# Kernel tuning notes

Hardware: AMD Instinct MI355X
Metric: run time of the kernel (lower is better)

Reference implementation:

```python
"""Hybrid decoder trunk: DEPTH layers, each a single pre-RMSNorm mixer sub-layer with
parallel head groups (Hymba-style).

One combined input projection produces [u_ssm | gate_ssm | q | k | v | gate_ret].
Head group A is an S5-style complex-diagonal state-space layer (16-channel groups,
each driving a 64-dim complex state, ZOH discretisation, associative scan, Re(C s)+D u,
then GELU + sigmoid-GLU). Head group B is RetNet retention in chunkwise-recurrent form
(rotary positions, multi-scale per-head decay, per-head RMS group norm). Each branch
is rescaled by a learned vector and multiplied by its own SiLU gate, the branch outputs
are concatenated over head groups and mapped back by one output projection, then added
to the residual stream. A final RMSNorm follows the last layer.

Inputs:  x (BATCH, SEQ, D_MODEL) float32 plus per-layer stacked parameters.
Output:  (BATCH, SEQ, D_MODEL).
"""
import math
import jax, jax.numpy as jnp
from jax import lax

D_MODEL = 4096
BATCH = 4
SEQ = 2048
DEPTH = 2

D_SSM = D_MODEL // 2
D_RET = D_MODEL // 2
D_MIX = D_SSM + D_RET
SSM_GROUP = 16
N_SSM_GROUPS = D_SSM // SSM_GROUP
SSM_STATE = 64
RET_HEADS = 8
RET_HEAD_DIM = D_RET // RET_HEADS
RET_CHUNK = 128
ROPE_BASE = 10000.0
EPS = 1e-6
DT_MIN = 0.001
DT_MAX = 0.1
D_IN_PROJ = 2 * D_SSM + 4 * D_RET


def rmsnorm(x, w):
    xf = x.astype(jnp.float32)
    y = xf * lax.rsqrt(jnp.mean(xf * xf, axis=-1, keepdims=True) + EPS)
    return (y * w.astype(jnp.float32)).astype(x.dtype)


def s5_mixer(u, lam_re, lam_im, b_re, b_im, c_re, c_im, d_skip, log_dt, w_glu, b_glu):
    """u: (B, L, D_SSM) -> (B, L, D_SSM), causal complex-diagonal SSM + GLU."""
    f32 = jnp.float32
    bsz, seq, _ = u.shape
    ug = u.astype(f32).reshape(bsz, seq, N_SSM_GROUPS, SSM_GROUP)
    lr = lam_re.astype(f32)
    li = lam_im.astype(f32)
    dt = jnp.exp(log_dt.astype(f32))[:, None]
    mag = jnp.exp(lr * dt)
    ab_re = mag * jnp.cos(li * dt)
    ab_im = mag * jnp.sin(li * dt)
    num_re = ab_re - 1.0
    num_im = ab_im
    den = lr * lr + li * li
    co_re = (num_re * lr + num_im * li) / den
    co_im = (num_im * lr - num_re * li) / den
    br = b_re.astype(f32)
    bi = b_im.astype(f32)
    bb_re = co_re[..., None] * br - co_im[..., None] * bi
    bb_im = co_re[..., None] * bi + co_im[..., None] * br
    bu_re = jnp.einsum('blgh,gnh->blgn', ug, bb_re)
    bu_im = jnp.einsum('blgh,gnh->blgn', ug, bb_im)
    a_re = jnp.broadcast_to(ab_re, (1, seq) + ab_re.shape)
    a_im = jnp.broadcast_to(ab_im, (1, seq) + ab_im.shape)

    def combine(e1, e2):
        a1r, a1i, b1r, b1i = e1
        a2r, a2i, b2r, b2i = e2
        return (a2r * a1r - a2i * a1i,
                a2r * a1i + a2i * a1r,
                a2r * b1r - a2i * b1i + b2r,
                a2r * b1i + a2i * b1r + b2i)

    _, _, s_re, s_im = lax.associative_scan(combine, (a_re, a_im, bu_re, bu_im), axis=1)
    y = (jnp.einsum('blgn,ghn->blgh', s_re, c_re.astype(f32))
         - jnp.einsum('blgn,ghn->blgh', s_im, c_im.astype(f32))
         + d_skip.astype(f32).reshape(N_SSM_GROUPS, SSM_GROUP) * ug)
    y = jax.nn.gelu(y.reshape(bsz, seq, D_SSM))
    y = y * jax.nn.sigmoid(y @ w_glu.astype(f32) + b_glu.astype(f32))
    return y


def rope(t, cos, sin):
    half = t.shape[-1] // 2
    t1, t2 = t[..., :half], t[..., half:]
    return jnp.concatenate([t1 * cos - t2 * sin, t2 * cos + t1 * sin], axis=-1)


def retention_mixer(q, k, v):
    """q,k,v: (B, L, D_RET) -> (B, L, D_RET), chunkwise-recurrent retention."""
    f32 = jnp.float32
    bsz, seq, _ = q.shape
    nc = seq // RET_CHUNK

    def heads(t):
        return t.astype(f32).reshape(bsz, seq, RET_HEADS, RET_HEAD_DIM).transpose(0, 2, 1, 3)

    q, k, v = heads(q), heads(k), heads(v)
    pos = jnp.arange(seq, dtype=f32)
    inv_freq = ROPE_BASE ** (-jnp.arange(0, RET_HEAD_DIM, 2, dtype=f32) / RET_HEAD_DIM)
    ang = pos[:, None] * inv_freq[None, :]
    cos, sin = jnp.cos(ang), jnp.sin(ang)
    q = rope(q, cos, sin)
    k = rope(k, cos, sin) * (RET_HEAD_DIM ** -0.5)
    log_gamma = jnp.log1p(-jnp.power(2.0, -5.0 - jnp.arange(RET_HEADS, dtype=f32)))

    qc = q.reshape(bsz, RET_HEADS, nc, RET_CHUNK, RET_HEAD_DIM)
    kc = k.reshape(bsz, RET_HEADS, nc, RET_CHUNK, RET_HEAD_DIM)
    vc = v.reshape(bsz, RET_HEADS, nc, RET_CHUNK, RET_HEAD_DIM)
    idx = jnp.arange(RET_CHUNK, dtype=f32)
    rel = idx[:, None] - idx[None, :]
    causal = rel >= 0
    decay_in = jnp.where(causal[None],
                         jnp.exp(jnp.where(causal, rel, 0.0)[None] * log_gamma[:, None, None]),
                         0.0)
    scores = jnp.einsum('bhnid,bhnjd->bhnij', qc, kc) * decay_in[None, :, None]
    out_intra = jnp.einsum('bhnij,bhnje->bhnie', scores, vc)
    zeta = jnp.exp((RET_CHUNK - 1.0 - idx)[None, :] * log_gamma[:, None])
    u_chunk = jnp.einsum('bhnjd,bhnje,hj->bhnde', kc, vc, zeta)
    gamma_c = jnp.exp(RET_CHUNK * log_gamma)

    def step(r, u_i):
        return r * gamma_c[None, :, None, None] + u_i, r

    r0 = jnp.zeros((bsz, RET_HEADS, RET_HEAD_DIM, RET_HEAD_DIM), f32)
    _, r_prev = lax.scan(step, r0, jnp.moveaxis(u_chunk, 2, 0))
    xi = jnp.exp((idx + 1.0)[None, :] * log_gamma[:, None])
    out_cross = jnp.einsum('bhnid,nbhde->bhnie', qc, r_prev) * xi[None, :, None, :, None]
    out = (out_intra + out_cross).reshape(bsz, RET_HEADS, seq, RET_HEAD_DIM)
    out = out * lax.rsqrt(jnp.mean(out * out, axis=-1, keepdims=True) + EPS)
    return out.transpose(0, 2, 1, 3).reshape(bsz, seq, D_RET)


def hybrid_layer(x, norm_w, w_in, lam_re, lam_im, b_re, b_im, c_re, c_im, d_skip,
                 log_dt, w_glu, b_glu, ssm_norm_w, ret_norm_w, w_out):
    f32 = jnp.float32
    h = rmsnorm(x, norm_w)
    proj = h @ w_in
    o1 = D_SSM
    o2 = o1 + D_SSM
    o3 = o2 + D_RET
    o4 = o3 + D_RET
    o5 = o4 + D_RET
    u, g_ssm, q, k, v, g_ret = (proj[..., :o1], proj[..., o1:o2], proj[..., o2:o3],
                                proj[..., o3:o4], proj[..., o4:o5], proj[..., o5:])
    y_ssm = s5_mixer(u, lam_re, lam_im, b_re, b_im, c_re, c_im, d_skip, log_dt, w_glu, b_glu)
    y_ssm = rmsnorm(y_ssm, ssm_norm_w) * jax.nn.silu(g_ssm.astype(f32))
    y_ret = retention_mixer(q, k, v) * ret_norm_w.astype(f32) * jax.nn.silu(g_ret.astype(f32))
    y = jnp.concatenate([y_ssm, y_ret], axis=-1).astype(x.dtype)
    return x + y @ w_out


def setup_inputs(seed: int = 0) -> dict:
    key = jax.random.key(seed)
    ks = jax.random.split(key, 20)
    f32 = jnp.float32
    G, N, H = N_SSM_GROUPS, SSM_STATE, SSM_GROUP
    x = jax.random.normal(ks[0], (BATCH, SEQ, D_MODEL), f32)
    norm_w = 1.0 + 0.02 * jax.random.normal(ks[1], (DEPTH, D_MODEL), f32)
    w_in = jax.random.normal(ks[2], (DEPTH, D_MODEL, D_IN_PROJ), f32) * (D_MODEL ** -0.5)
    ssm_lambda_re = -0.5 + 0.01 * jax.random.normal(ks[3], (DEPTH, G, N), f32)
    ssm_lambda_im = (jnp.pi * jnp.arange(N, dtype=f32))[None, None, :] \
        + 0.01 * jax.random.normal(ks[4], (DEPTH, G, N), f32)
    ssm_b_re = jax.random.normal(ks[5], (DEPTH, G, N, H), f32) * ((2.0 * H) ** -0.5)
    ssm_b_im = jax.random.normal(ks[6], (DEPTH, G, N, H), f32) * ((2.0 * H) ** -0.5)
    ssm_c_re = jax.random.normal(ks[7], (DEPTH, G, H, N), f32) * (0.5 ** 0.5)
    ssm_c_im = jax.random.normal(ks[8], (DEPTH, G, H, N), f32) * (0.5 ** 0.5)
    ssm_d = jax.random.normal(ks[9], (DEPTH, D_SSM), f32)
    ssm_log_dt = jax.random.uniform(ks[10], (DEPTH, G), f32,
                                    minval=math.log(DT_MIN), maxval=math.log(DT_MAX))
    ssm_w_glu = jax.random.normal(ks[11], (DEPTH, D_SSM, D_SSM), f32) * (D_SSM ** -0.5)
    ssm_b_glu = 0.01 * jax.random.normal(ks[12], (DEPTH, D_SSM), f32)
    ssm_norm_w = 1.0 + 0.02 * jax.random.normal(ks[13], (DEPTH, D_SSM), f32)
    ret_norm_w = 1.0 + 0.02 * jax.random.normal(ks[14], (DEPTH, D_RET), f32)
    w_out = jax.random.normal(ks[15], (DEPTH, D_MIX, D_MODEL), f32) * (D_MIX ** -0.5)
    final_norm_w = 1.0 + 0.02 * jax.random.normal(ks[16], (D_MODEL,), f32)
    return {"x": x, "norm_w": norm_w, "w_in": w_in,
            "ssm_lambda_re": ssm_lambda_re, "ssm_lambda_im": ssm_lambda_im,
            "ssm_b_re": ssm_b_re, "ssm_b_im": ssm_b_im,
            "ssm_c_re": ssm_c_re, "ssm_c_im": ssm_c_im,
            "ssm_d": ssm_d, "ssm_log_dt": ssm_log_dt,
            "ssm_w_glu": ssm_w_glu, "ssm_b_glu": ssm_b_glu,
            "ssm_norm_w": ssm_norm_w, "ret_norm_w": ret_norm_w,
            "w_out": w_out, "final_norm_w": final_norm_w}


def reference(x, norm_w, w_in, ssm_lambda_re, ssm_lambda_im, ssm_b_re, ssm_b_im,
              ssm_c_re, ssm_c_im, ssm_d, ssm_log_dt, ssm_w_glu, ssm_b_glu,
              ssm_norm_w, ret_norm_w, w_out, final_norm_w):
    h = x
    for layer in range(DEPTH):
        h = hybrid_layer(h, norm_w[layer], w_in[layer],
                         ssm_lambda_re[layer], ssm_lambda_im[layer],
                         ssm_b_re[layer], ssm_b_im[layer],
                         ssm_c_re[layer], ssm_c_im[layer],
                         ssm_d[layer], ssm_log_dt[layer],
                         ssm_w_glu[layer], ssm_b_glu[layer],
                         ssm_norm_w[layer], ret_norm_w[layer], w_out[layer])
    return rmsnorm(h, final_norm_w)
```

## Files before the change

### kernel.hip

```cpp
#include <hip/hip_runtime.h>
#include <hip/hip_cooperative_groups.h>
#include <cstdio>
#include <cstdint>
namespace cg = cooperative_groups;

#ifndef FAST_SSM
#define FAST_SSM 1
#endif
#ifndef FAST_RET
#define FAST_RET 1
#endif

#ifndef ONE_LAUNCH
#define ONE_LAUNCH 1
#endif

#define LAS __attribute__((address_space(3)))
typedef unsigned short bf16_t;
typedef short bf16x8 __attribute__((ext_vector_type(8)));
typedef float f32x4 __attribute__((ext_vector_type(4)));
typedef float f32x2 __attribute__((ext_vector_type(2)));
typedef unsigned u32x4 __attribute__((ext_vector_type(4)));
typedef unsigned u32x2 __attribute__((ext_vector_type(2)));

// ... 198 lines not shown
}
using pg8::Unit;
typedef f32x4 Acc[2][2][4][2];

struct EpiInProj {
    static constexpr bool PERM = true, AFTER_DRAIN = false, MIDK = false;
    const LAS float* rs; bf16_t *a2u, *gs, *q, *k, *gr; const float* rope;
    __device__ __forceinline__ void operator()(const Acc& acc, const Unit& u, int wr, int wc, int fr, int fq) const {
        asm volatile("" : "+v"(fr), "+v"(fq));
        const int type = u.pn >> 3, colt = (u.pn & 7) << 8, c8 = wc * 32 + 8 * fq;
#pragma unroll
        for (int ai = 0; ai < 2; ++ai)
#pragma unroll
            for (int m = 0; m < 4; ++m) {
                const int lr = wr * 64 + fr + ai * 128 + m * 16, r = u.pm * 256 + lr; const float s = rs[lr];
                f32x4 v[2][2];
#pragma unroll
                for (int bj = 0; bj < 2; ++bj)
#pragma unroll
                    for (int n = 0; n < 2; ++n) v[bj][n] = acc[ai][bj][m][n] * s;
                if (type == 0) {
#pragma unroll
                    for (int bj = 0; bj < 2; ++bj) { const int col = colt + bj * 128 + c8;
                        u32x4 w; w.x = cvt_pk_bf16(v[bj][0][0], v[bj][0][1]); w.y = cvt_pk_bf16(v[bj][0][2], v[bj][0][3]); w.z = cvt_pk_bf16(v[bj][1][0], v[bj][1][1]); w.w = cvt_pk_bf16(v[bj][1][2], v[bj][1][3]);
                        *(u32x4*)(a2u + ((size_t)((col >> 4) * 512 + (r >> 4)) * A2LD + (r & 15) * 16 + (col & 15))) = w; }
                } else if (type == 1 || type == 4) {
                    bf16_t* dst = (type == 1 ? gs : gr) + (size_t)r * 2048 + colt + c8;
#pragma unroll
                    for (int bj = 0; bj < 2; ++bj) {
                        u32x4 w; w.x = cvt_pk_bf16(silu_f(v[bj][0][0]), silu_f(v[bj][0][1])); w.y = cvt_pk_bf16(silu_f(v[bj][0][2]), silu_f(v[bj][0][3]));
                        w.z = cvt_pk_bf16(silu_f(v[bj][1][0]), silu_f(v[bj][1][1])); w.w = cvt_pk_bf16(silu_f(v[bj][1][2]), silu_f(v[bj][1][3]));
                        *(u32x4*)(dst + bj * 128) = w; }
                } else {
                    const float sc = (type == 3) ? 0.0625f : 1.f;
                    const f32x4* cs = (const f32x4*)(rope + ((size_t)(r & 2047) * 128 + c8) * 2);
                    float o1[8], o2[8];
#pragma unroll
                    for (int jj = 0; jj < 4; ++jj) { const f32x4 t = cs[jj];
                        const float a0 = v[0][jj >> 1][(jj & 1) * 2], b0 = v[1][jj >> 1][(jj & 1) * 2], a1 = v[0][jj >> 1][(jj & 1) * 2 + 1], b1 = v[1][jj >> 1][(jj & 1) * 2 + 1];
                        o1[2 * jj] = (a0 * t[0] - b0 * t[1]) * sc; o2[2 * jj] = (b0 * t[0] + a0 * t[1]) * sc;
                        o1[2 * jj + 1] = (a1 * t[2] - b1 * t[3]) * sc; o2[2 * jj + 1] = (b1 * t[2] + a1 * t[3]) * sc; }
                    bf16_t* dst = (type == 2 ? q : k) + (size_t)r * 2048 + colt + c8;
                    u32x4 w; w.x = cvt_pk_bf16(o1[0], o1[1]); w.y = cvt_pk_bf16(o1[2], o1[3]); w.z = cvt_pk_bf16(o1[4], o1[5]); w.w = cvt_pk_bf16(o1[6], o1[7]);
                    *(u32x4*)dst = w;
                    w.x = cvt_pk_bf16(o2[0], o2[1]); w.y = cvt_pk_bf16(o2[2], o2[3]); w.z = cvt_pk_bf16(o2[4], o2[5]); w.w = cvt_pk_bf16(o2[6], o2[7]);
                    *(u32x4*)(dst + 128) = w;
                }
                asm volatile("" ::: "memory");
            }
    }
};
struct EpiVT {
    static constexpr bool PERM = true, AFTER_DRAIN = false, MIDK = false;
    const LAS float* rs; bf16_t* vt;
    __device__ __forceinline__ void operator()(const Acc& acc, const Unit& u, int wr, int wc, int fr, int fq) const {
        asm volatile("" : "+v"(fr), "+v"(fq));
        f32x4 sv[2][2];
#pragma unroll
        for (int bj = 0; bj < 2; ++bj)
#pragma unroll
            for (int n = 0; n < 2; ++n) sv[bj][n] = *(const LAS f32x4*)(rs + bj * 128 + wc * 32 + 8 * fq + 4 * n);
#pragma unroll
        for (int ai = 0; ai < 2; ++ai)
#pragma unroll
            for (int m = 0; m < 4; ++m) { bf16_t* dst = vt + (size_t)(u.pm * 256 + wr * 64 + fr + ai * 128 + m * 16) * MTOK + u.pn * 256 + wc * 32 + 8 * fq;
#pragma unroll
                for (int bj = 0; bj < 2; ++bj) { const f32x4 a = acc[ai][bj][m][0] * sv[bj][0], b = acc[ai][bj][m][1] * sv[bj][1];
// ... 113 lines not shown
typedef const __attribute__((address_space(4))) Args* ArgsP;
struct Frame {
    LAS unsigned char* lds; int tid, lane, wave, vcu, G, bid; unsigned char* ws;
};

__device__ __forceinline__ void transpose_item(const float* W, int K, int N, bf16_t* WT, const float* ks0, const float* ks1, int ksplit, int remap, int item, int lane) {
    const int nblk = N / 64, kb = item / nblk, nb = item % nblk, k0 = 64 * kb, nq = lane & 15, kq = lane >> 4; int n0 = 64 * nb;
    const float* wp = W + (size_t)(k0 + 16 * kq) * N + n0 + 4 * nq;
    f32x4 v[16];
#pragma unroll
    for (int i = 0; i < 16; ++i) v[i] = *(const f32x4*)(wp + (size_t)i * N);
    if (ks0) { const float* ks = ((k0 < ksplit) ? ks0 + k0 : ks1 + (k0 - ksplit)) + 16 * kq;
#pragma unroll
        for (int i = 0; i < 4; ++i) { const f32x4 sc = *(const f32x4*)(ks + 4 * i);
#pragma unroll
            for (int j = 0; j < 4; ++j) v[4 * i + j] = v[4 * i + j] * sc[j]; } }
    if (remap) { if (n0 >= 10240) n0 -= 2048; else if (n0 >= 8192) n0 += 2048; }
#pragma unroll
    for (int c = 0; c < 4; ++c) { bf16_t* dst = WT + (size_t)(n0 + 4 * nq + c) * K + k0 + 16 * kq;
        u32x4 o0, o1;
        o0.x = pk2(v[0][c], v[1][c]); o0.y = pk2(v[2][c], v[3][c]); o0.z = pk2(v[4][c], v[5][c]); o0.w = pk2(v[6][c], v[7][c]);
        o1.x = pk2(v[8][c], v[9][c]); o1.y = pk2(v[10][c], v[11][c]); o1.z = pk2(v[12][c], v[13][c]); o1.w = pk2(v[14][c], v[15][c]);
        *(u32x4*)dst = o0; *(u32x4*)(dst + 8) = o1; }
}

__device__ __forceinline__ void ssm_mats_item(const Frame& F, ArgsP a, int l, int g) {
    const int lg = l * NG + g, tid = F.tid;
    LAS float* apr = (LAS float*)F.lds;
    LAS float* api = apr + 17 * 64;
    LAS float* bbr = api + 17 * 64;
    LAS float* bbi = bbr + 1024;
    LAS float* crs = bbi + 1024;
    LAS float* cis = crs + 1024;
    LAS float* Kt = cis + 1024;
    const float dtf = expf(a->in[I_LOGDT][lg]);
    for (int e = tid; e < 17 * 64; e += 512) { const int tau = e >> 6, n = e & 63; const float lr = a->in[I_LRE][lg * 64 + n], li = a->in[I_LIM][lg * 64 + n];
        float c, s; cis_d((double)li * (double)dtf * tau, c, s); const float mag = expf(lr * dtf * (float)tau); apr[e] = mag * c; api[e] = mag * s; }
    for (int e = tid; e < 1024; e += 512) { crs[e] = a->in[I_CRE][(size_t)lg * 1024 + e]; cis[e] = a->in[I_CIM][(size_t)lg * 1024 + e]; }
    __syncthreads();
    for (int e = tid; e < 1024; e += 512) { const int n = e >> 4; const float lr = a->in[I_LRE][lg * 64 + n], li = a->in[I_LIM][lg * 64 + n];
        const float nr = apr[64 + n] - 1.f, ni = api[64 + n], den = lr * lr + li * li, cor = (nr * lr + ni * li) / den, coi = (ni * lr - nr * li) / den;
        const float br = a->in[I_BRE][(size_t)lg * 1024 + e], bi = a->in[I_BIM][(size_t)lg * 1024 + e];
        bbr[e] = cor * br - coi * bi; bbi[e] = cor * bi + coi * br; }
    if (tid < 64) ((float2*)(F.ws + WS_A16))[lg * 64 + tid] = make_float2(apr[16 * 64 + tid], api[16 * 64 + tid]);
    __syncthreads();
    { const int tau = tid >> 5, hp = (tid >> 1) & 15, h0 = (tid & 1) * 8; float sum[8];
#pragma unroll
      for (int j = 0; j < 8; ++j) sum[j] = 0.f;
      for (int n = 0; n < 64; ++n) { const float cr = crs[hp * 64 + n], ci = cis[hp * 64 + n], ar = apr[tau * 64 + n], ai = api[tau * 64 + n], pr = cr * ar - ci * ai, pi = cr * ai + ci * ar;
          const f32x4 b0 = *(const LAS f32x4*)(bbr + n * 16 + h0), b1 = *(const LAS f32x4*)(bbr + n * 16 + h0 + 4), d0 = *(const LAS f32x4*)(bbi + n * 16 + h0), d1 = *(const LAS f32x4*)(bbi + n * 16 + h0 + 4);
#pragma unroll
          for (int j = 0; j < 4; ++j) { sum[j] += pr * b0[j] - pi * d0[j]; sum[4 + j] += pr * b1[j] - pi * d1[j]; } }
#pragma unroll
      for (int j = 0; j < 8; ++j) Kt[(tau << 8) + (hp << 4) + h0 + j] = sum[j]; }
    __syncthreads();
    bf16_t* bt2 = (bf16_t*)(F.ws + WS_BT2) + (size_t)lg * 256 * A2LD;
    for (int e = tid; e < 256 * A2LD / 8; e += 512) { const int row = e / 48, c0 = (e % 48) * 8, t = row >> 4, hp = row & 15; float v[8];
        if (c0 < 256) { const int j = c0 >> 4, h0 = c0 & 15;
#pragma unroll
            for (int i = 0; i < 8; ++i) v[i] = (t >= j) ? Kt[((t - j) << 8) + (hp << 4) + h0 + i] : 0.f;
        } else { const int nn = c0 - 256;
#pragma unroll
            for (int i = 0; i < 8; ++i) { const int n = (nn + i) & 63; const float cr = crs[hp * 64 + n], ci = cis[hp * 64 + n], ar = apr[(t + 1) * 64 + n], ai = api[(t + 1) * 64 + n];
                v[i] = (nn < 64) ? (cr * ar - ci * ai) : -(cr * ai + ci * ar); } }
        u32x4 w; w.x = pk2(v[0], v[1]); w.y = pk2(v[2], v[3]); w.z = pk2(v[4], v[5]); w.w = pk2(v[6], v[7]);
        *(u32x4*)(bt2 + (size_t)row * A2LD + c0) = w; }
    bf16_t* pm = (bf16_t*)(F.ws + WS_PM) + (size_t)lg * 256 * 256;
    for (int e = tid; e < 256 * 256 / 8; e += 512) { const int row = e >> 5, c0 = (e & 31) * 8; float v[8];
        if (row < 128) { const int n = row & 63, im = row >> 6, j = c0 >> 4, h0 = c0 & 15; const float ar = apr[(15 - j) * 64 + n], ai = api[(15 - j) * 64 + n];
#pragma unroll
            for (int i = 0; i < 8; ++i) { const float br = bbr[n * 16 + h0 + i], bi = bbi[n * 16 + h0 + i]; v[i] = im ? (ar * bi + ai * br) : (ar * br - ai * bi); }
        } else {
#pragma unroll
            for (int i = 0; i < 8; ++i) v[i] = 0.f; }
        u32x4 w; w.x = pk2(v[0], v[1]); w.y = pk2(v[2], v[3]); w.z = pk2(v[4], v[5]); w.w = pk2(v[6], v[7]);
        *(u32x4*)(pm + (size_t)row * 256 + c0) = w; }
    __syncthreads();
}

__device__ __forceinline__ void p0_prologue(const Frame& F, ArgsP a) {
    for (int it = F.vcu; it < DEPTH * NG; it += F.G) ssm_mats_item(F, a, it / NG, it % NG);
    { float2* rope = (float2*)(F.ws + WS_ROPE);
      for (int e = F.vcu * 512 + F.tid; e < SEQ * 128; e += F.G * 512) { const int pos = e >> 7, i = e & 127;
          const double inv = (double)expf(-(float)(2 * i) * (9.210340371976184f / 256.0f)); float c, s; cis_d((double)pos * inv, c, s); rope[e] = make_float2(c, s); } }
    const int gw = F.vcu * 8 + F.wave, NGW = F.G * 8;
    for (int m = gw; m < MTOK; m += NGW) {
        const f32x4* xr = (const f32x4*)(a->in[I_X] + (size_t)m * DM) + F.lane; float ss = 0.f; f32x4 v[16];
#pragma unroll
        for (int j = 0; j < 16; ++j) { v[j] = xr[64 * j]; ss += (v[j][0] * v[j][0] + v[j][1] * v[j][1]) + (v[j][2] * v[j][2] + v[j][3] * v[j][3]); }
        ss = wave_sum(ss);
        u32x2* o = (u32x2*)((bf16_t*)(F.ws + WS_XB) + (size_t)m * DM) + F.lane;
#pragma unroll
        for (int j = 0; j < 16; ++j) { u32x2 w; w.x = pk2(v[j][0], v[j][1]); w.y = pk2(v[j][2], v[j][3]); o[64 * j] = w; }
        ((float*)(F.ws + WS_SSQX))[(size_t)m * 64 + F.lane] = (F.lane == 0) ? ss : 0.f;
    }
    constexpr int I_IN = (DM / 64) * (NPROJ / 64), I_GLU = (DS / 64) * (DS / 64), I_OUT = (DM / 64) * (DM / 64), I_L = I_IN + I_GLU + I_OUT;
    for (int it = gw; it < DEPTH * I_L; it += NGW) {
        const int l = it / I_L; int r = it % I_L;
        if (r < I_IN) { transpose_item(a->in[I_WIN] + (size_t)l * DM * NPROJ, DM, NPROJ, (bf16_t*)(F.ws + WS_WTIN) + (size_t)l * NPROJ * DM, a->in[I_NORMW] + l * DM, a->in[I_NORMW] + l * DM, 1 << 30, 1, r, F.lane); continue; } r -= I_IN;
        if (r < I_GLU) { transpose_item(a->in[I_WGLU] + (size_t)l * DS * DS, DS, DS, (bf16_t*)(F.ws + WS_WTGLU) + (size_t)l * DS * DS, nullptr, nullptr, 1 << 30, 0, r, F.lane); continue; } r -= I_GLU;
        transpose_item(a->in[I_WOUT] + (size_t)l * DM * DM, DM, DM, (bf16_t*)(F.ws + WS_WTOUT) + (size_t)l * DM * DM, a->in[I_SNW] + l * DS, a->in[I_RNW] + l * DR, DS, 0, r, F.lane);
    }
}

__device__ __forceinline__ void stash_rstd(const Frame& F, const float* slots, int nslot, int panel, float inv_dim) {
    __syncthreads();
    if (F.tid < 256) { const f32x4* p = (const f32x4*)(slots + (size_t)(panel * 256 + F.tid) * nslot); float s = 0.f;
        for (int j = 0; j < nslot / 4; ++j) { const f32x4 t = p[j]; s += (t[0] + t[1]) + (t[2] + t[3]); }
        ((LAS float*)(F.lds + STASH_OFF))[F.tid] = __builtin_amdgcn_rsqf(s * inv_dim + EPS); }
    __syncthreads();
}

__device__ __forceinline__ void p1_inproj(const Frame& F, int l) {
    const bf16_t* xb = (const bf16_t*)(F.ws + WS_XB); const bf16_t* wt = (const bf16_t*)(F.ws + WS_WTIN) + (size_t)l * NPROJ * DM;
    const LAS float* rs = (const LAS float*)(F.lds + STASH_OFF);
    { pg8::StaticOrder S; S.init(MTOK, 10240, F.G, F.bid); Unit u0; S.next(0, u0);
      stash_rstd(F, (const float*)(F.ws + WS_SSQX), 64, u0.pm, 1.f / DM);
      pg8::Gemm g{xb, wt, DM, DM, DM, -1};
      EpiInProj E{rs, (bf16_t*)(F.ws + WS_A2U), (bf16_t*)(F.ws + WS_GS), (bf16_t*)(F.ws + WS_Q), (bf16_t*)(F.ws + WS_K), (bf16_t*)(F.ws + WS_GR), (const float*)(F.ws + WS_ROPE)};
      pg8::gemm_phase<EpiInProj, pg8::StaticOrder, true, true>(F.lds, g, S, E, F.tid); }
    { pg8::StaticOrder S; S.init(DR, MTOK, F.G, F.bid); Unit u0; S.next(0, u0);
      stash_rstd(F, (const float*)(F.ws + WS_SSQX), 64, u0.pn, 1.f / DM);
      pg8::Gemm g{wt + (size_t)10240 * DM, xb, DM, DM, DM, -1};
      EpiVT E{rs, (bf16_t*)(F.ws + WS_VT)};
      pg8::gemm_phase<EpiVT, pg8::StaticOrder, true, true>(F.lds, g, S, E, F.tid); }
}

__device__ __forceinline__ void p2_ssm(const Frame& F, ArgsP a, int l) {
    for (int it = F.vcu; it < NG * 2; it += F.G) {
        const int g = it >> 1, bp = it & 1, lg = l * NG + g;
// ... 43 lines not shown
            { const bf16_t* qp = qg + (tokq + wr * 32 + l31) * DR + h * 256 + 8 * hh;
#pragma unroll
              for (int s = 0; s < 16; ++s) qf[s] = *(const bf16x8*)(qp + 16 * s); }
            f32x16 oacc[4];
#pragma unroll
            for (int db = 0; db < 4; ++db)
#pragma unroll
                for (int r = 0; r < 16; ++r) oacc[db][r] = 0.f;
#define RT_DMA(kt_, bf_) do { const char* kb_ = (const char*)(kg + ((size_t)(b * SEQ + (kt_) * 64) * DR + h * 256)) + koff; const char* vb_ = (const char*)(vtg + ((size_t)(h * 256) * MTOK + b * SEQ + (kt_) * 64)) + voff; \
            _Pragma("unroll") for (int i_ = 0; i_ < 4; ++i_) __builtin_amdgcn_global_load_lds((const unsigned*)(kb_ + i_ * 65536), (LAS unsigned*)(lds + RT_K0 + (bf_) * 32768 + (w + 8 * i_) * 1024), 16, 0, 0); \
            _Pragma("unroll") for (int i_ = 0; i_ < 4; ++i_) __builtin_amdgcn_global_load_lds((const unsigned*)(vb_ + i_ * 1048576), (LAS unsigned*)(lds + RT_V0 + (bf_) * 32768 + (w + 8 * i_) * 1024), 16, 0, 0); } while (0)
            RT_DMA(0, 0);
            asm volatile("s_waitcnt vmcnt(0)" ::: "memory"); RT_BAR();
            for (int kt = 0; kt < ntile; ++kt) {
                const int bf = kt & 1;
                if (kt + 1 < ntile) RT_DMA(kt + 1, bf ^ 1);
                int lo_ = lane; asm volatile("" : "+v"(lo_));
                const int l31 = lo_ & 31, hh = lo_ >> 5, x15 = l31 & 15, m4 = ((l31 >> 1) & 7) << 4, lane = lo_;
                f32x16 st;
#pragma unroll
                for (int r = 0; r < 16; ++r) st[r] = 0.f;
                { const LAS unsigned char* kb = lds + RT_K0 + bf * 32768 + (32 * wc + l31) * 512;
#define RT_KRD(dst, s0) do { _Pragma("unroll") for (int j_ = 0; j_ < 4; ++j_) dst[j_] = *(const LAS bf16x8*)(kb + ((((2 * ((s0) + j_)) | hh) ^ x15) << 4)); } while (0)
#define RT_KMM(src, s0) do { _Pragma("unroll") for (int j_ = 0; j_ < 4; ++j_) st = __builtin_amdgcn_mfma_f32_32x32x16_bf16(src[j_], qf[(s0) + j_], st, 0, 0, 0); } while (0)
                  bf16x8 ka[4], kc[4];
                  RT_KRD(ka, 0); __builtin_amdgcn_sched_barrier(0);
                  RT_KRD(kc, 4); RT_KMM(ka, 0); __builtin_amdgcn_sched_barrier(0);
                  RT_KRD(ka, 8); RT_KMM(kc, 4); __builtin_amdgcn_sched_barrier(0);
                  RT_KRD(kc, 12); RT_KMM(ka, 8); __builtin_amdgcn_sched_barrier(0);
                  RT_KMM(kc, 12); __builtin_amdgcn_sched_barrier(0);
#undef RT_KRD
#undef RT_KMM
                }
                { const int nb = (2 * qi - kt) * 64 - 32 * wc - 4 * hh;
                  const bool diag = kt >= 2 * qi; const int lim = wr * 32 + l31 + nb;
                  unsigned pk[8];
#pragma unroll
                  for (int i = 0; i < 8; ++i) { const int r0 = 2 * i, r1 = 2 * i + 1, o0 = (r0 & 3) + 8 * (r0 >> 2), o1 = (r1 & 3) + 8 * (r1 >> 2);
                      float v0 = st[r0] * __builtin_amdgcn_exp2f((float)(nb - o0) * lg2), v1 = st[r1] * __builtin_amdgcn_exp2f((float)(nb - o1) * lg2);
                      if (diag) { v0 = (o0 <= lim) ? v0 : 0.f; v1 = (o1 <= lim) ? v1 : 0.f; }
                      pk[i] = cvt_pk_bf16(v0, v1); }
                  LAS unsigned char* pw = lds + RT_P + ((wr * 2 + wc) * 2) * 1024 + lane * 16;
                  *(LAS u32x4*)pw = (u32x4){pk[0], pk[1], pk[2], pk[3]}; *(LAS u32x4*)(pw + 1024) = (u32x4){pk[4], pk[5], pk[6], pk[7]}; }
                RT_BAR();
                { bf16x8 pf[2][2];
#pragma unroll
                  for (int kb2 = 0; kb2 < 2; ++kb2)
#pragma unroll
                      for (int s = 0; s < 2; ++s) pf[kb2][s] = *(const LAS bf16x8*)(lds + RT_P + ((wr * 2 + kb2) * 2 + s) * 1024 + lane * 16);
                  const LAS unsigned char* vb = lds + RT_V0 + bf * 32768 + (128 * wc + l31) * 128 + 8 * hh;
#define RT_VRD(dst, db) do { _Pragma("unroll") for (int j_ = 0; j_ < 4; ++j_) { const int v_ = 4 * (j_ >> 1) + 2 * (j_ & 1); \
                      const u32x2 lo_ = *(const LAS u32x2*)(vb + (db) * 4096 + ((v_ << 4) ^ m4)), hi_ = *(const LAS u32x2*)(vb + (db) * 4096 + (((v_ + 1) << 4) ^ m4)); \
                      dst[j_] = (u32x4){lo_.x, lo_.y, hi_.x, hi_.y}; } } while (0)
#define RT_VMM(src, db) do { _Pragma("unroll") for (int j_ = 0; j_ < 4; ++j_) oacc[db] = __builtin_amdgcn_mfma_f32_32x32x16_bf16(pf[j_ >> 1][j_ & 1], __builtin_bit_cast(bf16x8, src[j_]), oacc[db], 0, 0, 0); } while (0)
                  u32x4 va[4], vc[4];
                  RT_VRD(va, 0); __builtin_amdgcn_sched_barrier(0);
                  RT_VRD(vc, 1); RT_VMM(va, 0); __builtin_amdgcn_sched_barrier(0);
                  RT_VRD(va, 2); RT_VMM(vc, 1); __builtin_amdgcn_sched_barrier(0);
                  RT_VRD(vc, 3); RT_VMM(va, 2); __builtin_amdgcn_sched_barrier(0);
                  RT_VMM(vc, 3); __builtin_amdgcn_sched_barrier(0);
#undef RT_VRD
#undef RT_VMM
                }
                asm volatile("s_waitcnt vmcnt(0)" ::: "memory"); RT_BAR();
            }
            int le_ = tid; asm volatile("" : "+v"(le_));
            const int tide = le_, l31e = le_ & 31, hhe = (le_ >> 5) & 1;
            float ssr[16];
#pragma unroll
            for (int r = 0; r < 16; ++r) { const float rf = __builtin_amdgcn_exp2f((float)(wr * 32 + 4 * hhe + (r & 3) + 8 * (r >> 2)) * lg2); float s2 = 0.f;
#pragma unroll
                for (int db = 0; db < 4; ++db) { const float o = oacc[db][r] * rf; oacc[db][r] = o; s2 += o * o; }
                s2 = xor_add<1>(s2); s2 = xor_add<2>(s2); s2 = xor_add<4>(s2); s2 = xor_add<8>(s2); s2 = xor_add<16>(s2); ssr[r] = s2; }
            if (l31e == 0) {
#pragma unroll
                for (int i = 0; i < 4; ++i) *(LAS f32x4*)(lds + RT_RED + w * 128 + hhe * 64 + i * 16) = (f32x4){ssr[4 * i], ssr[4 * i + 1], ssr[4 * i + 2], ssr[4 * i + 3]}; }
            RT_BAR();
#pragma unroll
            for (int i = 0; i < 4; ++i) { const f32x4 t = *(const LAS f32x4*)(lds + RT_RED + (w ^ 4) * 128 + hhe * 64 + i * 16);
#pragma unroll
                for (int j = 0; j < 4; ++j) ssr[4 * i + j] = __builtin_amdgcn_rsqf((ssr[4 * i + j] + t[j]) * (1.f / 256.f) + EPS); }
#pragma unroll
            for (int r = 0; r < 16; ++r) { LAS unsigned char* ow = lds + (wr * 32 + 4 * hhe + (r & 3) + 8 * (r >> 2)) * RT_OLD + (128 * wc + l31e) * 2;
#pragma unroll
                for (int db = 0; db < 4; ++db) *(LAS unsigned short*)(ow + db * 64) = (unsigned short)f2bf(oacc[db][r] * ssr[r]); }
            RT_BAR();
#pragma unroll
            for (int i = 0; i < 8; ++i) { const int idx = i * 512 + tide, row = idx >> 5, ch = idx & 31; const size_t tok = tokq + row;
                const u32x4 o = *(const LAS u32x4*)(lds + row * RT_OLD + ch * 16), gv = *(const u32x4*)(grg + tok * DR + h * 256 + ch * 8);
                u32x4 y;
                y.x = cvt_pk_bf16(bf2f(o.x & 0xffffu) * bf2f(gv.x & 0xffffu), bf2f(o.x >> 16) * bf2f(gv.x >> 16)); y.y = cvt_pk_bf16(bf2f(o.y & 0xffffu) * bf2f(gv.y & 0xffffu), bf2f(o.y >> 16) * bf2f(gv.y >> 16));
                y.z = cvt_pk_bf16(bf2f(o.z & 0xffffu) * bf2f(gv.z & 0xffffu), bf2f(o.z >> 16) * bf2f(gv.z >> 16)); y.w = cvt_pk_bf16(bf2f(o.w & 0xffffu) * bf2f(gv.w & 0xffffu), bf2f(o.w >> 16) * bf2f(gv.w >> 16));
                *(u32x4*)(ycat + tok * DM + DS + h * 256 + ch * 8) = y; }
            asm volatile("s_waitcnt vmcnt(0)" ::: "memory"); RT_BAR();
#undef RT_DMA
        }
    }
}

__device__ __forceinline__ void p3_glu(const Frame& F, ArgsP a, int l) {
    pg8::StaticOrder S; S.init(MTOK, DS, F.G, F.bid);
    pg8::Gemm g{(const bf16_t*)(F.ws + WS_YG), (const bf16_t*)(F.ws + WS_WTGLU) + (size_t)l * DS * DS, DS, DS, DS, -1};
    EpiGlu E{(const bf16_t*)(F.ws + WS_YG), (const bf16_t*)(F.ws + WS_GS), a->in[I_BGLU] + (size_t)l * DS, (bf16_t*)(F.ws + WS_YCAT), (float*)(F.ws + WS_SSQ2)};
    pg8::gemm_phase<EpiGlu, pg8::StaticOrder, true, true>(F.lds, g, S, E, F.tid);
}
// ... 18 lines not shown
}

constexpr int NPH = 2 + 4 * DEPTH;
__global__ void __launch_bounds__(512, 2) mk_fwd(Args args) {
    extern __shared__ __attribute__((aligned(16))) unsigned char lds_raw[];
    cg::grid_group grid = cg::this_grid();
    Frame F; F.lds = (LAS unsigned char*)lds_raw; F.G = gridDim.x;
    const int wave0 = __builtin_amdgcn_readfirstlane((int)threadIdx.x >> 6);
    for (int ph = args.ph_lo; ph < args.ph_hi; ++ph) {
        ArgsP ap = (ArgsP)__builtin_amdgcn_kernarg_segment_ptr(); asm volatile("" : "+s"(ap));
        { unsigned m_ = ~0u; asm volatile("" : "+s"(m_)); int t_ = wave0 * 64 + (int)__builtin_amdgcn_mbcnt_hi(m_, __builtin_amdgcn_mbcnt_lo(m_, 0u)); asm volatile("" : "+v"(t_)); F.tid = t_; F.lane = t_ & 63; F.wave = wave0;
          int b_ = blockIdx.x; asm volatile("" : "+s"(b_)); F.bid = b_; F.vcu = (F.G % 8 == 0) ? (b_ % 8) * (F.G / 8) + b_ / 8 : b_;
          size_t z_ = 0; asm volatile("" : "+s"(z_)); F.ws = ap->ws + z_; }
#ifndef PHMASK
#define PHMASK 127
#endif
        if (ph == 0) { if (PHMASK & 1) p0_prologue(F, ap); }
        else if (ph == NPH - 1) { if (PHMASK & 32) p5_final(F, ap); }
        else { const int l = (ph - 1) >> 2, s = (ph - 1) & 3;
            if (s == 0) { if (PHMASK & 2) p1_inproj(F, l); }
            else if (s == 1) {
#if FAST_SSM
                if (PHMASK & 4) p2_ssm(F, ap, l);
#endif
#if FAST_RET
                if (PHMASK & 64) p2_ret(F);
#endif
            }
            else if (s == 2) { if (PHMASK & 8) p3_glu(F, ap, l); }
            else { if (PHMASK & 16) p4_out(F, ap, l); } }
#ifdef REPEAT_MASK
        __syncthreads();
        { const int s2 = (ph - 1) & 3, l2 = (ph - 1) >> 2;
          if (ph == 0) { if (REPEAT_MASK & 1) p0_prologue(F, ap); }
          else if (ph < NPH - 1) {
            if (s2 == 0 && (REPEAT_MASK & 2)) p1_inproj(F, l2);
            if (s2 == 1 && (REPEAT_MASK & 4)) p2_ssm(F, ap, l2);
            if (s2 == 1 && (REPEAT_MASK & 64)) p2_ret(F);
            if (s2 == 2 && (REPEAT_MASK & 8)) p3_glu(F, ap, l2);
            if (s2 == 3 && (REPEAT_MASK & 16)) p4_out(F, ap, l2); } }
#endif
        if (ph + 1 < args.ph_hi) grid.sync();
    }
}

__global__ void __launch_bounds__(64) naive_ssm(Args args, int l) {
    const int b = blockIdx.x >> 7, g = blockIdx.x & 127, lg = l * NG + g, n = threadIdx.x;
    const double dt = (double)expf(args.in[I_LOGDT][lg]);
    const float lr = args.in[I_LRE][lg * 64 + n], li = args.in[I_LIM][lg * 64 + n];
    float ac, as; cis_d((double)li * dt, ac, as); const float mag = expf(lr * (float)dt); const float ar = mag * ac, ai = mag * as;
    const float nr = ar - 1.f, ni = ai, den = lr * lr + li * li, cor = (nr * lr + ni * li) / den, coi = (ni * lr - nr * li) / den;
    float bbr[16], bbi[16], cr[16], ci[16];
#pragma unroll
    for (int h = 0; h < 16; ++h) { const float br = args.in[I_BRE][(size_t)(lg * 64 + n) * 16 + h], bi = args.in[I_BIM][(size_t)(lg * 64 + n) * 16 + h];
        bbr[h] = cor * br - coi * bi; bbi[h] = cor * bi + coi * br; cr[h] = args.in[I_CRE][(size_t)(lg * 16 + h) * 64 + n]; ci[h] = args.in[I_CIM][(size_t)(lg * 16 + h) * 64 + n]; }
    const float dsk = args.in[I_D][(size_t)l * DS + g * 16 + (n & 15)];
    const bf16_t* a2g = (const bf16_t*)(args.ws + WS_A2U) + (size_t)g * 512 * A2LD; bf16_t* yg = (bf16_t*)(args.ws + WS_YG);
    float sr = 0.f, si = 0.f;
    for (int t = 0; t < SEQ; ++t) {
        const u32x4* up = (const u32x4*)(a2g + (size_t)(b * 128 + (t >> 4)) * A2LD + (t & 15) * 16); const u32x4 u0 = up[0], u1 = up[1];
        float uv[16];
        uv[0] = bf2f(u0.x & 0xffffu); uv[1] = bf2f(u0.x >> 16); uv[2] = bf2f(u0.y & 0xffffu); uv[3] = bf2f(u0.y >> 16); uv[4] = bf2f(u0.z & 0xffffu); uv[5] = bf2f(u0.z >> 16); uv[6] = bf2f(u0.w & 0xffffu); uv[7] = bf2f(u0.w >> 16);
        uv[8] = bf2f(u1.x & 0xffffu); uv[9] = bf2f(u1.x >> 16); uv[10] = bf2f(u1.y & 0xffffu); uv[11] = bf2f(u1.y >> 16); uv[12] = bf2f(u1.z & 0xffffu); uv[13] = bf2f(u1.z >> 16); uv[14] = bf2f(u1.w & 0xffffu); uv[15] = bf2f(u1.w >> 16);
        float bur = 0.f, bui = 0.f;
#pragma unroll
        for (int h = 0; h < 16; ++h) { bur += bbr[h] * uv[h]; bui += bbi[h] * uv[h]; }
        const float nsr = ar * sr - ai * si + bur, nsi = ar * si + ai * sr + bui; sr = nsr; si = nsi;
// ... 3 lines not shown
        if (n < 16) yg[(size_t)(b * SEQ + t) * DS + g * 16 + n] = (bf16_t)f2bf(gelu_tanh_f(y + dsk * um));
    }
}

constexpr int NR_KLD = 264;
__global__ void __launch_bounds__(256) naive_ret(Args args, int l) {
    extern __shared__ __attribute__((aligned(16))) unsigned char sm[];
    bf16_t* Qs = (bf16_t*)sm;
    bf16_t* Ks = Qs + 32 * 256;
    float* Ss = (float*)(Ks + 64 * NR_KLD);
    float* red = Ss + 32 * 64;
    const int qt = blockIdx.x & 63, h = (blockIdx.x >> 6) & 7, b = blockIdx.x >> 9, tid = threadIdx.x, lane = tid & 63, wv = tid >> 6;
    const bf16_t* q = (const bf16_t*)(args.ws + WS_Q); const bf16_t* k = (const bf16_t*)(args.ws + WS_K); const bf16_t* vt = (const bf16_t*)(args.ws + WS_VT); const bf16_t* gr = (const bf16_t*)(args.ws + WS_GR);
    const int tok0 = b * SEQ + qt * 32;
    for (int e = tid; e < 32 * 32; e += 256) { const int r = e >> 5, c = (e & 31) * 8; *(u32x4*)(Qs + r * 256 + c) = *(const u32x4*)(q + (size_t)(tok0 + r) * DR + h * 256 + c); }
    const float lg2 = log2f(1.f - exp2f(-5.f - (float)h));
    float o[32];
#pragma unroll
    for (int r = 0; r < 32; ++r) o[r] = 0.f;
    const int ntile = qt / 2 + 1;
    for (int kt = 0; kt < ntile; ++kt) {
        __syncthreads();
        for (int e = tid; e < 64 * 32; e += 256) { const int r = e >> 5, c = (e & 31) * 8; *(u32x4*)(Ks + r * NR_KLD + c) = *(const u32x4*)(k + (size_t)(b * SEQ + kt * 64 + r) * DR + h * 256 + c); }
        __syncthreads();
        { const int key = lane, rg = wv; float acc[8];
#pragma unroll
          for (int r = 0; r < 8; ++r) acc[r] = 0.f;
          for (int d = 0; d < 256; d += 8) { const u32x4 kv = *(const u32x4*)(Ks + key * NR_KLD + d);
              const float k0 = bf2f(kv.x & 0xffffu), k1 = bf2f(kv.x >> 16), k2 = bf2f(kv.y & 0xffffu), k3 = bf2f(kv.y >> 16), k4 = bf2f(kv.z & 0xffffu), k5 = bf2f(kv.z >> 16), k6 = bf2f(kv.w & 0xffffu), k7 = bf2f(kv.w >> 16);
#pragma unroll
              for (int r = 0; r < 8; ++r) { const u32x4 qv = *(const u32x4*)(Qs + (rg * 8 + r) * 256 + d);
                  acc[r] += bf2f(qv.x & 0xffffu) * k0 + bf2f(qv.x >> 16) * k1 + bf2f(qv.y & 0xffffu) * k2 + bf2f(qv.y >> 16) * k3 + bf2f(qv.z & 0xffffu) * k4 + bf2f(qv.z >> 16) * k5 + bf2f(qv.w & 0xffffu) * k6 + bf2f(qv.w >> 16) * k7; } }
#pragma unroll
          for (int r = 0; r < 8; ++r) { const int i = qt * 32 + rg * 8 + r, j = kt * 64 + key; Ss[(rg * 8 + r) * 64 + key] = (i >= j) ? acc[r] * exp2f((float)(i - j) * lg2) : 0.f; } }
        __syncthreads();
        { const bf16_t* vr = vt + (size_t)(h * 256 + tid) * MTOK + b * SEQ + kt * 64;
          for (int kk = 0; kk < 64; kk += 8) { const u32x4 vv = *(const u32x4*)(vr + kk);
              const float v0 = bf2f(vv.x & 0xffffu), v1 = bf2f(vv.x >> 16), v2 = bf2f(vv.y & 0xffffu), v3 = bf2f(vv.y >> 16), v4 = bf2f(vv.z & 0xffffu), v5 = bf2f(vv.z >> 16), v6 = bf2f(vv.w & 0xffffu), v7 = bf2f(vv.w >> 16);
#pragma unroll
              for (int r = 0; r < 32; ++r) { const f32x4 s0 = *(const f32x4*)(Ss + r * 64 + kk), s1 = *(const f32x4*)(Ss + r * 64 + kk + 4);
                  o[r] += s0[0] * v0 + s0[1] * v1 + s0[2] * v2 + s0[3] * v3 + s1[0] * v4 + s1[1] * v5 + s1[2] * v6 + s1[3] * v7; } } }
    }
    __syncthreads();
#pragma unroll
    for (int r = 0; r < 32; ++r) { const float p = wave_sum(o[r] * o[r]); if (lane == 0) red[r * 4 + wv] = p; }
    __syncthreads();
    bf16_t* ycat = (bf16_t*)(args.ws + WS_YCAT);
#pragma unroll
    for (int r = 0; r < 32; ++r) { const float ss = (red[r * 4] + red[r * 4 + 1]) + (red[r * 4 + 2] + red[r * 4 + 3]); const float rstd = __builtin_amdgcn_rsqf(ss * (1.f / 256.f) + EPS);
        const size_t tok = (size_t)(tok0 + r); ycat[tok * DM + DS + h * 256 + tid] = (bf16_t)f2bf(o[r] * rstd * bf2f(gr[tok * DR + h * 256 + tid])); }
}

extern "C" void kernel_launch(void* const* d_in, const int* in_sizes, int n_in, void* d_out, int out_size, void* d_ws, size_t ws_size, hipStream_t stream) {
    static int grid = 0;
    if (grid == 0) {
        if (n_in != 17 || in_sizes[0] != MTOK * DM || out_size != MTOK * DM || ws_size < WS_END) { fprintf(stderr, "kernel_launch: unexpected problem (n_in %d, x %d, out %d, ws %zu)\n", n_in, n_in > 0 ? in_sizes[0] : -1, out_size, ws_size); grid = -1; return; }
        int dev = 0, cus = 0, per_cu = 0;
        hipGetDevice(&dev); hipDeviceGetAttribute(&cus, hipDeviceAttributeMultiprocessorCount, dev);
        if (hipFuncSetAttribute((const void*)mk_fwd, hipFuncAttributeMaxDynamicSharedMemorySize, LDS_BYTES) != hipSuccess) { fprintf(stderr, "kernel_launch: hipFuncSetAttribute failed\n"); grid = -1; return; }
        hipFuncSetAttribute((const void*)naive_ret, hipFuncAttributeMaxDynamicSharedMemorySize, 65536);
        hipOccupancyMaxActiveBlocksPerMultiprocessor(&per_cu, (const void*)mk_fwd, 512, LDS_BYTES);
        (void)hipGetLastError();
        if (per_cu < 1) fprintf(stderr, "kernel_launch: occupancy query says %d blocks per CU\n", per_cu);
        grid = cus;
        if (grid != 256) fprintf(stderr, "kernel_launch: %d CUs (phase balance assumes 256)\n", grid);
        for (int c = 0; c < grid; ++c) { pg8::StaticOrder S; Unit u0, u;
            S.init(MTOK, 10240, grid, c); S.next(0, u0); for (int i = 1; S.next(i, u); ++i) if (u.pm != u0.pm) { fprintf(stderr, "kernel_launch: in-proj unit order breaks the one-panel-per-workgroup assumption\n"); grid = -1; return; }
// ... 30 lines not shown
```

Before: 2.819 ms.

## Fold retention decay into rotary-scaled Q/K and restage SSM prologue parameters in LDS

The per-position retention decay is split into factors applied to Q and K in the input-projection epilogue, as gamma^(r mod 128) and gamma^-(r mod 128), so the attention loop only scales off-diagonal chunks by one factor and masks the diagonal. The per-row output decay rescale before the group norm is removed. The SSM matrix prologue now loads B, C and lambda once into LDS with a transposed C copy and adds unroll pragmas, avoiding repeated global reads. The risk is precision loss from gamma^-127 growth in bf16 K for the strongest decay heads, and extra LDS use in the prologue.

```diff
diff --git a/kernel.hip b/kernel.hip
--- a/kernel.hip
+++ b/kernel.hip
@@ -254,7 +254,9 @@
                         w.z = cvt_pk_bf16(silu_f(v[bj][1][0]), silu_f(v[bj][1][1])); w.w = cvt_pk_bf16(silu_f(v[bj][1][2]), silu_f(v[bj][1][3]));
                         *(u32x4*)(dst + bj * 128) = w; }
                 } else {
-                    const float sc = (type == 3) ? 0.0625f : 1.f;
+                    const float eh = __builtin_amdgcn_exp2f((float)(-5 - (u.pn & 7)));
+                    const float lg2h = -(eh * (1.f + eh * (0.5f + eh * (0.33333334f + eh * (0.25f + eh * (0.2f + eh * 0.16666667f)))))) * 1.4426950408889634f;
+                    const float sc = (type == 3) ? 0.0625f * __builtin_amdgcn_exp2f(-(float)(r & 127) * lg2h) : __builtin_amdgcn_exp2f((float)(r & 127) * lg2h);
                     const f32x4* cs = (const f32x4*)(rope + ((size_t)(r & 2047) * 128 + c8) * 2);
                     float o1[8], o2[8];
 #pragma unroll
@@ -434,22 +436,35 @@
     LAS float* bbi = bbr + 1024;
     LAS float* crs = bbi + 1024;
     LAS float* cis = crs + 1024;
-    LAS float* Kt = cis + 1024;
+    LAS float* crt = cis + 1024;
+    LAS float* cit = crt + 1024;
+    LAS float* Kt = cit + 1024;
+    LAS float* lrs = Kt + 4096;
+    LAS float* lis = lrs + 64;
+    { const float b0r = a->in[I_BRE][(size_t)lg * 1024 + tid], b1r = a->in[I_BRE][(size_t)lg * 1024 + 512 + tid], b0i = a->in[I_BIM][(size_t)lg * 1024 + tid], b1i = a->in[I_BIM][(size_t)lg * 1024 + 512 + tid];
+      const float c0r = a->in[I_CRE][(size_t)lg * 1024 + tid], c1r = a->in[I_CRE][(size_t)lg * 1024 + 512 + tid], c0i = a->in[I_CIM][(size_t)lg * 1024 + tid], c1i = a->in[I_CIM][(size_t)lg * 1024 + 512 + tid];
+      const float lx = (tid < 64) ? a->in[I_LRE][lg * 64 + tid] : ((tid < 128) ? a->in[I_LIM][lg * 64 + tid - 64] : 0.f);
+      bbr[tid] = b0r; bbr[512 + tid] = b1r; bbi[tid] = b0i; bbi[512 + tid] = b1i;
+      crs[tid] = c0r; crs[512 + tid] = c1r; cis[tid] = c0i; cis[512 + tid] = c1i;
+      { const int hp0 = tid >> 6, n0 = tid & 63; crt[n0 * 16 + hp0] = c0r; crt[n0 * 16 + hp0 + 8] = c1r; cit[n0 * 16 + hp0] = c0i; cit[n0 * 16 + hp0 + 8] = c1i; }
+      if (tid < 128) lrs[tid] = lx; }
     const float dtf = expf(a->in[I_LOGDT][lg]);
-    for (int e = tid; e < 17 * 64; e += 512) { const int tau = e >> 6, n = e & 63; const float lr = a->in[I_LRE][lg * 64 + n], li = a->in[I_LIM][lg * 64 + n];
+    __syncthreads();
+    for (int e = tid; e < 17 * 64; e += 512) { const int tau = e >> 6, n = e & 63; const float lr = lrs[n], li = lis[n];
         float c, s; cis_d((double)li * (double)dtf * tau, c, s); const float mag = expf(lr * dtf * (float)tau); apr[e] = mag * c; api[e] = mag * s; }
-    for (int e = tid; e < 1024; e += 512) { crs[e] = a->in[I_CRE][(size_t)lg * 1024 + e]; cis[e] = a->in[I_CIM][(size_t)lg * 1024 + e]; }
     __syncthreads();
-    for (int e = tid; e < 1024; e += 512) { const int n = e >> 4; const float lr = a->in[I_LRE][lg * 64 + n], li = a->in[I_LIM][lg * 64 + n];
+#pragma unroll
+    for (int k = 0; k < 2; ++k) { const int e = tid + 512 * k, n = e >> 4; const float lr = lrs[n], li = lis[n];
         const float nr = apr[64 + n] - 1.f, ni = api[64 + n], den = lr * lr + li * li, cor = (nr * lr + ni * li) / den, coi = (ni * lr - nr * li) / den;
-        const float br = a->in[I_BRE][(size_t)lg * 1024 + e], bi = a->in[I_BIM][(size_t)lg * 1024 + e];
+        const float br = bbr[e], bi = bbi[e];
         bbr[e] = cor * br - coi * bi; bbi[e] = cor * bi + coi * br; }
     if (tid < 64) ((float2*)(F.ws + WS_A16))[lg * 64 + tid] = make_float2(apr[16 * 64 + tid], api[16 * 64 + tid]);
     __syncthreads();
     { const int tau = tid >> 5, hp = (tid >> 1) & 15, h0 = (tid & 1) * 8; float sum[8];
 #pragma unroll
       for (int j = 0; j < 8; ++j) sum[j] = 0.f;
-      for (int n = 0; n < 64; ++n) { const float cr = crs[hp * 64 + n], ci = cis[hp * 64 + n], ar = apr[tau * 64 + n], ai = api[tau * 64 + n], pr = cr * ar - ci * ai, pi = cr * ai + ci * ar;
+#pragma unroll 4
+      for (int n = 0; n < 64; ++n) { const float cr = crt[n * 16 + hp], ci = cit[n * 16 + hp], ar = apr[tau * 64 + n], ai = api[tau * 64 + n], pr = cr * ar - ci * ai, pi = cr * ai + ci * ar;
           const f32x4 b0 = *(const LAS f32x4*)(bbr + n * 16 + h0), b1 = *(const LAS f32x4*)(bbr + n * 16 + h0 + 4), d0 = *(const LAS f32x4*)(bbi + n * 16 + h0), d1 = *(const LAS f32x4*)(bbi + n * 16 + h0 + 4);
 #pragma unroll
           for (int j = 0; j < 4; ++j) { sum[j] += pr * b0[j] - pi * d0[j]; sum[4 + j] += pr * b1[j] - pi * d1[j]; } }
@@ -457,6 +472,7 @@
       for (int j = 0; j < 8; ++j) Kt[(tau << 8) + (hp << 4) + h0 + j] = sum[j]; }
     __syncthreads();
     bf16_t* bt2 = (bf16_t*)(F.ws + WS_BT2) + (size_t)lg * 256 * A2LD;
+#pragma unroll 2
     for (int e = tid; e < 256 * A2LD / 8; e += 512) { const int row = e / 48, c0 = (e % 48) * 8, t = row >> 4, hp = row & 15; float v[8];
         if (c0 < 256) { const int j = c0 >> 4, h0 = c0 & 15;
 #pragma unroll
@@ -468,6 +484,7 @@
         u32x4 w; w.x = pk2(v[0], v[1]); w.y = pk2(v[2], v[3]); w.z = pk2(v[4], v[5]); w.w = pk2(v[6], v[7]);
         *(u32x4*)(bt2 + (size_t)row * A2LD + c0) = w; }
     bf16_t* pm = (bf16_t*)(F.ws + WS_PM) + (size_t)lg * 256 * 256;
+#pragma unroll 2
     for (int e = tid; e < 256 * 256 / 8; e += 512) { const int row = e >> 5, c0 = (e & 31) * 8; float v[8];
         if (row < 128) { const int n = row & 63, im = row >> 6, j = c0 >> 4, h0 = c0 & 15; const float ar = apr[(15 - j) * 64 + n], ai = api[(15 - j) * 64 + n];
 #pragma unroll
@@ -480,13 +497,13 @@
     __syncthreads();
 }
 
-__device__ __forceinline__ void p0_prologue(const Frame& F, ArgsP a) {
-    for (int it = F.vcu; it < DEPTH * NG; it += F.G) ssm_mats_item(F, a, it / NG, it % NG);
-    { float2* rope = (float2*)(F.ws + WS_ROPE);
+__device__ __forceinline__ void p0_prologue(const Frame& F, ArgsP a, int parts = 7) {
+    if (parts & 1) for (int it = F.vcu; it < DEPTH * NG; it += F.G) ssm_mats_item(F, a, it / NG, it % NG);
+    if (parts & 2) { float2* rope = (float2*)(F.ws + WS_ROPE);
       for (int e = F.vcu * 512 + F.tid; e < SEQ * 128; e += F.G * 512) { const int pos = e >> 7, i = e & 127;
           const double inv = (double)expf(-(float)(2 * i) * (9.210340371976184f / 256.0f)); float c, s; cis_d((double)pos * inv, c, s); rope[e] = make_float2(c, s); } }
     const int gw = F.vcu * 8 + F.wave, NGW = F.G * 8;
-    for (int m = gw; m < MTOK; m += NGW) {
+    if (parts & 2) for (int m = gw; m < MTOK; m += NGW) {
         const f32x4* xr = (const f32x4*)(a->in[I_X] + (size_t)m * DM) + F.lane; float ss = 0.f; f32x4 v[16];
 #pragma unroll
         for (int j = 0; j < 16; ++j) { v[j] = xr[64 * j]; ss += (v[j][0] * v[j][0] + v[j][1] * v[j][1]) + (v[j][2] * v[j][2] + v[j][3] * v[j][3]); }
@@ -497,7 +514,7 @@
         ((float*)(F.ws + WS_SSQX))[(size_t)m * 64 + F.lane] = (F.lane == 0) ? ss : 0.f;
     }
     constexpr int I_IN = (DM / 64) * (NPROJ / 64), I_GLU = (DS / 64) * (DS / 64), I_OUT = (DM / 64) * (DM / 64), I_L = I_IN + I_GLU + I_OUT;
-    for (int it = gw; it < DEPTH * I_L; it += NGW) {
+    if (parts & 4) for (int it = gw; it < DEPTH * I_L; it += NGW) {
         const int l = it / I_L; int r = it % I_L;
         if (r < I_IN) { transpose_item(a->in[I_WIN] + (size_t)l * DM * NPROJ, DM, NPROJ, (bf16_t*)(F.ws + WS_WTIN) + (size_t)l * NPROJ * DM, a->in[I_NORMW] + l * DM, a->in[I_NORMW] + l * DM, 1 << 30, 1, r, F.lane); continue; } r -= I_IN;
         if (r < I_GLU) { transpose_item(a->in[I_WGLU] + (size_t)l * DS * DS, DS, DS, (bf16_t*)(F.ws + WS_WTGLU) + (size_t)l * DS * DS, nullptr, nullptr, 1 << 30, 0, r, F.lane); continue; } r -= I_GLU;
@@ -607,14 +624,15 @@
 #undef RT_KRD
 #undef RT_KMM
                 }
-                { const int nb = (2 * qi - kt) * 64 - 32 * wc - 4 * hh;
-                  const bool diag = kt >= 2 * qi; const int lim = wr * 32 + l31 + nb;
+                { const bool diag = kt >= 2 * qi;
                   unsigned pk[8];
-#pragma unroll
-                  for (int i = 0; i < 8; ++i) { const int r0 = 2 * i, r1 = 2 * i + 1, o0 = (r0 & 3) + 8 * (r0 >> 2), o1 = (r1 & 3) + 8 * (r1 >> 2);
-                      float v0 = st[r0] * __builtin_amdgcn_exp2f((float)(nb - o0) * lg2), v1 = st[r1] * __builtin_amdgcn_exp2f((float)(nb - o1) * lg2);
-                      if (diag) { v0 = (o0 <= lim) ? v0 : 0.f; v1 = (o1 <= lim) ? v1 : 0.f; }
-                      pk[i] = cvt_pk_bf16(v0, v1); }
+                  if (!diag) { const float tf = __builtin_amdgcn_exp2f((float)(128 * (qi - (kt >> 1))) * lg2);
+#pragma unroll
+                      for (int i = 0; i < 8; ++i) pk[i] = cvt_pk_bf16(st[2 * i] * tf, st[2 * i + 1] * tf);
+                  } else { const int lim = wr * 32 + l31 + (2 * qi - kt) * 64 - 32 * wc - 4 * hh;
+#pragma unroll
+                      for (int i = 0; i < 8; ++i) { const int r0 = 2 * i, r1 = 2 * i + 1, o0 = (r0 & 3) + 8 * (r0 >> 2), o1 = (r1 & 3) + 8 * (r1 >> 2);
+                          pk[i] = cvt_pk_bf16((o0 <= lim) ? st[r0] : 0.f, (o1 <= lim) ? st[r1] : 0.f); } }
                   LAS unsigned char* pw = lds + RT_P + ((wr * 2 + wc) * 2) * 1024 + lane * 16;
                   *(LAS u32x4*)pw = (u32x4){pk[0], pk[1], pk[2], pk[3]}; *(LAS u32x4*)(pw + 1024) = (u32x4){pk[4], pk[5], pk[6], pk[7]}; }
                 RT_BAR();
@@ -643,9 +661,9 @@
             const int tide = le_, l31e = le_ & 31, hhe = (le_ >> 5) & 1;
             float ssr[16];
 #pragma unroll
-            for (int r = 0; r < 16; ++r) { const float rf = __builtin_amdgcn_exp2f((float)(wr * 32 + 4 * hhe + (r & 3) + 8 * (r >> 2)) * lg2); float s2 = 0.f;
-#pragma unroll
-                for (int db = 0; db < 4; ++db) { const float o = oacc[db][r] * rf; oacc[db][r] = o; s2 += o * o; }
+            for (int r = 0; r < 16; ++r) { float s2 = 0.f;
+#pragma unroll
+                for (int db = 0; db < 4; ++db) { const float o = oacc[db][r]; s2 += o * o; }
                 s2 = xor_add<1>(s2); s2 = xor_add<2>(s2); s2 = xor_add<4>(s2); s2 = xor_add<8>(s2); s2 = xor_add<16>(s2); ssr[r] = s2; }
             if (l31e == 0) {
 #pragma unroll
@@ -730,7 +748,7 @@
 #ifdef REPEAT_MASK
         __syncthreads();
         { const int s2 = (ph - 1) & 3, l2 = (ph - 1) >> 2;
-          if (ph == 0) { if (REPEAT_MASK & 1) p0_prologue(F, ap); }
+          if (ph == 0) { if (REPEAT_MASK & 1) p0_prologue(F, ap); if (REPEAT_MASK >> 8) p0_prologue(F, ap, REPEAT_MASK >> 8); }
           else if (ph < NPH - 1) {
             if (s2 == 0 && (REPEAT_MASK & 2)) p1_inproj(F, l2);
             if (s2 == 1 && (REPEAT_MASK & 4)) p2_ssm(F, ap, l2);
@@ -800,7 +818,7 @@
               for (int r = 0; r < 8; ++r) { const u32x4 qv = *(const u32x4*)(Qs + (rg * 8 + r) * 256 + d);
                   acc[r] += bf2f(qv.x & 0xffffu) * k0 + bf2f(qv.x >> 16) * k1 + bf2f(qv.y & 0xffffu) * k2 + bf2f(qv.y >> 16) * k3 + bf2f(qv.z & 0xffffu) * k4 + bf2f(qv.z >> 16) * k5 + bf2f(qv.w & 0xffffu) * k6 + bf2f(qv.w >> 16) * k7; } }
 #pragma unroll
-          for (int r = 0; r < 8; ++r) { const int i = qt * 32 + rg * 8 + r, j = kt * 64 + key; Ss[(rg * 8 + r) * 64 + key] = (i >= j) ? acc[r] * exp2f((float)(i - j) * lg2) : 0.f; } }
+          for (int r = 0; r < 8; ++r) { const int i = qt * 32 + rg * 8 + r, j = kt * 64 + key; Ss[(rg * 8 + r) * 64 + key] = (i >= j) ? acc[r] * exp2f((float)(128 * ((i >> 7) - (j >> 7))) * lg2) : 0.f; } }
         __syncthreads();
         { const bf16_t* vr = vt + (size_t)(h * 256 + tid) * MTOK + b * SEQ + kt * 64;
           for (int kk = 0; kk < 64; kk += 8) { const u32x4 vv = *(const u32x4*)(vr + kk);
```

New measurement: 2.774 ms. About the same (-1.6%).
